# Kernel tuning notes

Measured on AMD Instinct MI355X. Metric: run time of the kernel, lower is better.

## Reference

```python
import math
import jax
import jax.numpy as jnp
from jax import lax

D_MODEL = 1024
BATCH = 2
SEQ = 8192
DEPTH = 2

GRID_W = 64
CTX_LEN = 256
EPS = 1e-6
F32 = jnp.float32

F_GROUPS = 4
F_GROUP_DIM = D_MODEL // 16
F_WIDTH = F_GROUPS * F_GROUP_DIM
DA_HEADS = 4
DA_QK_DIM = D_MODEL // 16
DA_V_DIM = 2 * DA_QK_DIM
DA_QK_WIDTH = DA_HEADS * 2 * DA_QK_DIM
DA_WIDTH = DA_HEADS * DA_V_DIM
ATT_SCALE = DA_QK_DIM ** -0.5
QBLOCK = 128
ROPE_BASE = 10000.0
CV_WIDTH = D_MODEL // 4
CONV_TAPS = 31
POOL_WINDOWS = (2, 4, 8, 16)
P_GROUP_DIM = D_MODEL // 16
P_WIDTH = len(POOL_WINDOWS) * P_GROUP_DIM
N_BRANCH = 4
D_FF = ((8 * D_MODEL // 3 + 127) // 128) * 128
FFN_TAPS = 3

OFF_F = 0
OFF_Q = OFF_F + F_WIDTH
OFF_K = OFF_Q + DA_QK_WIDTH
OFF_V = OFF_K + DA_QK_WIDTH
OFF_C = OFF_V + DA_WIDTH
OFF_P = OFF_C + 2 * CV_WIDTH
OFF_G = OFF_P + P_WIDTH
IN_WIDTH = OFF_G + N_BRANCH * D_MODEL


def rmsnorm(x, g):
    xf = x.astype(F32)
    y = xf * lax.rsqrt(jnp.mean(xf * xf, axis=-1, keepdims=True) + EPS)
    return (y * g.astype(F32)).astype(x.dtype)


def layernorm(x, g, b):
    xf = x.astype(F32)
    mu = jnp.mean(xf, axis=-1, keepdims=True)
    var = jnp.mean(jnp.square(xf - mu), axis=-1, keepdims=True)
    return ((xf - mu) * lax.rsqrt(var + EPS) * g.astype(F32) + b.astype(F32)).astype(x.dtype)


def dwconv(x, w, b):
    taps = w.shape[0]
    pad = (taps - 1) // 2
    y = lax.conv_general_dilated(x, w[:, None, :].astype(x.dtype), (1,), [(pad, taps - 1 - pad)],
                                 dimension_numbers=('NWC', 'WIO', 'NWC'),
                                 feature_group_count=x.shape[-1])
    return y + b


def axial_tables(rows, dtype):
    nf = DA_QK_DIM // 4
    inv = ROPE_BASE ** (-jnp.arange(nf, dtype=F32) / nf)
    r = jnp.repeat(jnp.arange(rows, dtype=F32), GRID_W)
    col = jnp.tile(jnp.arange(GRID_W, dtype=F32), rows)
    ar = r[:, None] * inv
    ac = col[:, None] * inv
    sh = (rows * GRID_W, 1, 1, nf)
    return (jnp.cos(ar).reshape(sh).astype(dtype), jnp.sin(ar).reshape(sh).astype(dtype),
            jnp.cos(ac).reshape(sh).astype(dtype), jnp.sin(ac).reshape(sh).astype(dtype))


def rot_half(x, cos, sin):
    m = x.shape[-1] // 2
    x1, x2 = x[..., :m], x[..., m:]
    return jnp.concatenate([x1 * cos - x2 * sin, x2 * cos + x1 * sin], axis=-1)


def axial_rope(x, rope):
    cos_r, sin_r, cos_c, sin_c = rope
    n = x.shape[-1] // 2
    return jnp.concatenate([rot_half(x[..., :n], cos_r, sin_r), rot_half(x[..., n:], cos_c, sin_c)], axis=-1)


def diff_attention(q, k, v, lam):
    b, lq = q.shape[0], q.shape[1]
    nb = lq // QBLOCK
    qb = (q * ATT_SCALE).reshape(b, nb, QBLOCK, DA_HEADS, 2, DA_QK_DIM).swapaxes(0, 1)

    def block(qi):
        s = jnp.einsum('bqhmd,bkhmd->bhmqk', qi, k).astype(F32)
        pr = jax.nn.softmax(s, axis=-1)
        w = pr[:, :, 0] - lam * pr[:, :, 1]
        return jnp.einsum('bhqk,bkhd->bqhd', w.astype(v.dtype), v)

    o = lax.map(block, qb)
    return o.swapaxes(0, 1).reshape(b, lq, DA_HEADS, DA_V_DIM)


def fourier_mix(u):
    b, l, _ = u.shape
    ug = u.astype(F32).reshape(b, l, F_GROUPS, F_GROUP_DIM)
    y = jnp.real(jnp.fft.fft2(ug, axes=(1, 3), norm='ortho'))
    return y.reshape(b, l, F_WIDTH).astype(u.dtype)


def conformer_conv(u, dw_w, dw_b, ln_g, ln_b):
    a, gt = jnp.split(u, 2, axis=-1)
    z = a * jax.nn.sigmoid(gt)
    z = dwconv(z, dw_w, dw_b)
    z = layernorm(z, ln_g, ln_b)
    return jax.nn.silu(z)


def multiscale_pool(u, pool_w, pool_scale):
    b, l, _ = u.shape
    uf = u.astype(F32)
    csum = jnp.concatenate([jnp.zeros((b, 1, P_WIDTH), F32), jnp.cumsum(uf, axis=1)], axis=1)
    t = jnp.arange(l)
    means = []
    for g, win in enumerate(POOL_WINDOWS):
        lo = jnp.clip(t - win // 2, 0, l - 1)
        hi = jnp.clip(t + win - win // 2 - 1, 0, l - 1)
        cs = csum[..., g * P_GROUP_DIM:(g + 1) * P_GROUP_DIM]
        cnt = (hi - lo + 1).astype(F32)[None, :, None]
        means.append((cs[:, hi + 1] - cs[:, lo]) / cnt)
    d = (jnp.concatenate(means, axis=-1) - uf).astype(u.dtype)
    d = d.reshape(b, l, len(POOL_WINDOWS), P_GROUP_DIM)
    y = jnp.einsum('blgc,gcd->blgd', d, pool_w).reshape(b, l, P_WIDTH)
    return y * pool_scale


def token_mixer(p, k_ctx, v_ctx, rope, lam, lam_init, subln_g, conv_dw_w, conv_dw_b, conv_ln_g, conv_ln_b,
                pool_w, pool_scale, wo_f, wo_a, wo_c, wo_p, w_out):
    b, l, _ = p.shape
    u_f = p[..., OFF_F:OFF_Q]
    q = p[..., OFF_Q:OFF_K].reshape(b, l, DA_HEADS, 2, DA_QK_DIM)
    k = p[..., OFF_K:OFF_V].reshape(b, l, DA_HEADS, 2, DA_QK_DIM)
    v = p[..., OFF_V:OFF_C].reshape(b, l, DA_HEADS, DA_V_DIM)
    u_c = p[..., OFF_C:OFF_P]
    u_p = p[..., OFF_P:OFF_G]
    gates = jax.nn.sigmoid(p[..., OFF_G:].astype(F32)).astype(p.dtype).reshape(b, l, N_BRANCH, D_MODEL)
    if rope is None:
        keys, vals = k, v
    else:
        q = axial_rope(q, rope)
        keys = jnp.concatenate([k_ctx, axial_rope(k, rope)], axis=1)
        vals = jnp.concatenate([v_ctx, v], axis=1)
    o_a = diff_attention(q, keys, vals, lam)
    o_a = (rmsnorm(o_a, subln_g) * (1.0 - lam_init)).reshape(b, l, DA_WIDTH)
    y = (gates[:, :, 0] * (fourier_mix(u_f) @ wo_f)
         + gates[:, :, 1] * (o_a @ wo_a)
         + gates[:, :, 2] * (conformer_conv(u_c, conv_dw_w, conv_dw_b, conv_ln_g, conv_ln_b) @ wo_c)
         + gates[:, :, 3] * (multiscale_pool(u_p, pool_w, pool_scale) @ wo_p))
    return y @ w_out


def conv_ffn(h, w_up, dw_w, dw_b, w_down):
    val, gt = jnp.split(h @ w_up, 2, axis=-1)
    gt = jax.nn.gelu(dwconv(gt, dw_w, dw_b), approximate=False)
    return (val * gt) @ w_down


def setup_inputs(seed: int = 0) -> dict:
    key = jax.random.key(seed)
    ks = jax.random.split(key, 30)

    def nrm(i, shape, s):
        return jax.random.normal(ks[i], shape, F32) * s

    L, D = DEPTH, D_MODEL
    return {
        "x": nrm(0, (BATCH, SEQ, D), 1.0),
        "c": nrm(1, (BATCH, D), 1.0),
        "ctx": nrm(2, (BATCH, CTX_LEN, D), 1.0),
        "c_ctx": nrm(3, (D,), 1.0),
        "norm1_g": 1.0 + nrm(4, (L, D), 0.02),
        "norm2_g": 1.0 + nrm(5, (L, D), 0.02),
        "ada_w": nrm(6, (L, D, 6 * D), 0.5 * D ** -0.5),
        "ada_b": nrm(7, (L, 6 * D), 0.02),
        "w_in": nrm(8, (L, D, IN_WIDTH), D ** -0.5),
        "lam_q1": nrm(9, (L, DA_QK_DIM), 0.1),
        "lam_k1": nrm(10, (L, DA_QK_DIM), 0.1),
        "lam_q2": nrm(11, (L, DA_QK_DIM), 0.1),
        "lam_k2": nrm(12, (L, DA_QK_DIM), 0.1),
        "subln_g": 1.0 + nrm(13, (L, DA_V_DIM), 0.02),
        "conv_dw_w": nrm(14, (L, CONV_TAPS, CV_WIDTH), CONV_TAPS ** -0.5),
        "conv_dw_b": nrm(15, (L, CV_WIDTH), 0.02),
        "conv_ln_g": 1.0 + nrm(16, (L, CV_WIDTH), 0.02),
        "conv_ln_b": nrm(17, (L, CV_WIDTH), 0.02),
        "pool_w": nrm(18, (L, len(POOL_WINDOWS), P_GROUP_DIM, P_GROUP_DIM), P_GROUP_DIM ** -0.5),
        "pool_scale": 1.0 + nrm(19, (L, P_WIDTH), 0.02),
        "wo_f": nrm(20, (L, F_WIDTH, D), F_WIDTH ** -0.5),
        "wo_a": nrm(21, (L, DA_WIDTH, D), DA_WIDTH ** -0.5),
        "wo_c": nrm(22, (L, CV_WIDTH, D), CV_WIDTH ** -0.5),
        "wo_p": nrm(23, (L, P_WIDTH, D), P_WIDTH ** -0.5),
        "w_out": nrm(24, (L, D, D), D ** -0.5),
        "w_up": nrm(25, (L, D, 2 * D_FF), D ** -0.5),
        "ffn_dw_w": nrm(26, (L, FFN_TAPS, D_FF), FFN_TAPS ** -0.5),
        "ffn_dw_b": nrm(27, (L, D_FF), 0.02),
        "w_down": nrm(28, (L, D_FF, D), D_FF ** -0.5),
        "final_g": 1.0 + nrm(29, (D,), 0.02),
    }


def reference(x, c, ctx, c_ctx, norm1_g, norm2_g, ada_w, ada_b, w_in, lam_q1, lam_k1, lam_q2, lam_k2,
              subln_g, conv_dw_w, conv_dw_b, conv_ln_g, conv_ln_b, pool_w, pool_scale, wo_f, wo_a, wo_c,
              wo_p, w_out, w_up, ffn_dw_w, ffn_dw_b, w_down, final_g):
    b = x.shape[0]
    n_ctx = ctx.shape[1]
    rows = x.shape[1] // GRID_W
    rope = axial_tables(rows, x.dtype)
    for l in range(DEPTH):
        last = l == DEPTH - 1
        lam_init = 0.8 - 0.6 * math.exp(-0.3 * l)
        lam = (jnp.exp(jnp.sum(lam_q1[l].astype(F32) * lam_k1[l].astype(F32)))
               - jnp.exp(jnp.sum(lam_q2[l].astype(F32) * lam_k2[l].astype(F32))) + lam_init)
        mod_x = (jax.nn.silu(c) @ ada_w[l] + ada_b[l])[:, None, :]
        mod_c = (jax.nn.silu(c_ctx) @ ada_w[l] + ada_b[l])[None, None, :]
        sh1, sc1, g1, sh2, sc2, g2 = jnp.split(mod_x, 6, axis=-1)
        csh1, csc1, cg1, csh2, csc2, cg2 = jnp.split(mod_c, 6, axis=-1)

        hc = rmsnorm(ctx, norm1_g[l]) * (1.0 + csc1) + csh1
        if last:
            kv_c = hc @ w_in[l][:, OFF_K:OFF_C]
        else:
            pc = hc @ w_in[l]
            kv_c = pc[..., OFF_K:OFF_C]
        k_c = kv_c[..., :DA_QK_WIDTH].reshape(b, n_ctx, DA_HEADS, 2, DA_QK_DIM)
        v_c = kv_c[..., DA_QK_WIDTH:].reshape(b, n_ctx, DA_HEADS, DA_V_DIM)

        hx = rmsnorm(x, norm1_g[l]) * (1.0 + sc1) + sh1
        x = x + g1 * token_mixer(hx @ w_in[l], k_c, v_c, rope, lam, lam_init, subln_g[l], conv_dw_w[l],
                                 conv_dw_b[l], conv_ln_g[l], conv_ln_b[l], pool_w[l], pool_scale[l],
                                 wo_f[l], wo_a[l], wo_c[l], wo_p[l], w_out[l])
        hx2 = rmsnorm(x, norm2_g[l]) * (1.0 + sc2) + sh2
        x = x + g2 * conv_ffn(hx2, w_up[l], ffn_dw_w[l], ffn_dw_b[l], w_down[l])

        if not last:
            ctx = ctx + cg1 * token_mixer(pc, None, None, None, lam, lam_init, subln_g[l], conv_dw_w[l],
                                          conv_dw_b[l], conv_ln_g[l], conv_ln_b[l], pool_w[l], pool_scale[l],
                                          wo_f[l], wo_a[l], wo_c[l], wo_p[l], w_out[l])
            hc2 = rmsnorm(ctx, norm2_g[l]) * (1.0 + csc2) + csh2
            ctx = ctx + cg2 * conv_ffn(hc2, w_up[l], ffn_dw_w[l], ffn_dw_b[l], w_down[l])
    return rmsnorm(x, final_g)
```

## Files before the change

### kernel.hip

```cpp
#include <hip/hip_runtime.h>
#include <cstdio>
#include <cstdint>

#define LAS __attribute__((address_space(3)))
#define GAS __attribute__((address_space(1)))
typedef unsigned short bf16_t;
typedef short bf16x8 __attribute__((ext_vector_type(8)));
typedef short s16x4 __attribute__((ext_vector_type(4)));
typedef float f32x2 __attribute__((ext_vector_type(2)));
typedef float f32x4 __attribute__((ext_vector_type(4)));
typedef float f32x16 __attribute__((ext_vector_type(16)));
typedef unsigned u32x2 __attribute__((ext_vector_type(2)));
typedef unsigned u32x4 __attribute__((ext_vector_type(4)));

#ifndef ATT_V
#define ATT_V 2
#endif
#ifndef MK_N_LAUNCHES
#define MK_N_LAUNCHES 1
#endif

constexpr int DM = 1024, SEQ = 8192, NBATCH = 2, CTXL = 256;
constexpr int ML = NBATCH * SEQ;
constexpr int MC = NBATCH * CTXL;
// ... 183 lines not shown
#pragma unroll
        for (int ai = 0; ai < 2; ++ai)
#pragma unroll
            for (int m = 0; m < 4; ++m) { const size_t ro = (size_t)(ai * 128 + wr * 64 + m * 16 + fr) * 1024 + col0;
#pragma unroll
                for (int bj = 0; bj < 2; ++bj)
#pragma unroll
                    for (int n = 0; n < 2; ++n) { const size_t off = ro + bj * 128 + n * 16; const f32x4 b = *(const f32x4*)(base + off); *(f32x4*)(out + off) = b + gv[bj][n] * acc[ai][bj][m][n]; } }
    }
};

struct EpiVal {
    static constexpr bool PERM = true, AFTER_DRAIN = false, RESCALE = false;
    const bf16_t* GT; bf16_t* H; const float* dww; const float* dwb;
    __device__ __forceinline__ void operator()(const f32x4 (&acc)[2][2][4][2], const Unit& u, int wr, int wc, int fr, int fq) const {
        const int pm = u.pm; const bool lat = pm < 64; const int R0 = pm * 256, t0 = lat ? (R0 & 8191) : 0, L = lat ? 8192 : 256;
        const int rl = wr * 64 + fr;
#pragma unroll
        for (int bj = 0; bj < 2; ++bj) { const int col = u.pn * 256 + bj * 128 + wc * 32 + 8 * fq;
            f32x4 w0[2], w1[2], w2[2], bb[2];
#pragma unroll
            for (int n = 0; n < 2; ++n) { w0[n] = *(const f32x4*)(dww + col + 4 * n); w1[n] = *(const f32x4*)(dww + 2816 + col + 4 * n); w2[n] = *(const f32x4*)(dww + 5632 + col + 4 * n); bb[n] = *(const f32x4*)(dwb + col + 4 * n); }
#pragma unroll
            for (int ai = 0; ai < 2; ++ai)
#pragma unroll
                for (int m = 0; m < 4; ++m) { const int rr = ai * 128 + m * 16 + rl, t = t0 + rr; const bf16_t* gp = GT + (size_t)(R0 + rr) * 2816 + col;
                    u32x4 gm = {0u, 0u, 0u, 0u}, gq = {0u, 0u, 0u, 0u}; const u32x4 g0 = *(const u32x4*)gp;
                    if (t > 0) gm = *(const u32x4*)(gp - 2816);
                    if (t < L - 1) gq = *(const u32x4*)(gp + 2816);
                    f32x4 o[2];
#pragma unroll
                    for (int n = 0; n < 2; ++n) { f32x4 c;
#pragma unroll
                        for (int j = 0; j < 4; ++j) { const int e = 4 * n + j; const unsigned wm = gm[e >> 1], wz = g0[e >> 1], wp = gq[e >> 1];
                            const float xm = (e & 1) ? __uint_as_float(wm & 0xffff0000u) : __uint_as_float(wm << 16), xz = (e & 1) ? __uint_as_float(wz & 0xffff0000u) : __uint_as_float(wz << 16),
                                        xp = (e & 1) ? __uint_as_float(wp & 0xffff0000u) : __uint_as_float(wp << 16);
                            c[j] = w0[n][j] * xm + w1[n][j] * xz + w2[n][j] * xp + bb[n][j]; }
                        const f32x2 ga = gelu_pk((f32x2){c[0], c[1]}), gb = gelu_pk((f32x2){c[2], c[3]});
                        const f32x4 v = acc[ai][bj][m][n]; o[n] = (f32x4){v[0] * ga.x, v[1] * ga.y, v[2] * gb.x, v[3] * gb.y}; }
                    *(u32x4*)(H + (size_t)(R0 + rr) * 2816 + col) = pack8(o[0], o[1]); }
        }
    }
};

struct EpiBranch {
    static constexpr bool PERM = true, AFTER_DRAIN = false, RESCALE = true;
    const unsigned char* G; bf16_t* Y;
    __device__ __forceinline__ void rescale(f32x4 (&acc)[2][2][4][2], const Unit& u, int t, int wr, int wc, int fr, int fq) const {
        const int bp = (t == 4) ? 0 : (t == 12) ? 1 : 2;
        const __amdgpu_buffer_rsrc_t rs = __builtin_amdgcn_make_buffer_rsrc((void*)G, 0, MT * 4096, 0x00020000);
        const int voff = (u.pm * 256 + wr * 64 + fr) * 4096 + u.pn * 256 + wc * 32 + 8 * fq;
#pragma unroll
        for (int ai = 0; ai < 2; ++ai)
#pragma unroll
            for (int m = 0; m < 4; ++m) {
#pragma unroll
                for (int bj = 0; bj < 2; ++bj) { const int so = (ai * 128 + m * 16) * 4096 + bj * 128 + bp * 1024;
                    const u32x2 p = __builtin_bit_cast(u32x2, __builtin_amdgcn_raw_buffer_load_b64(rs, voff, so, 0)), q = __builtin_bit_cast(u32x2, __builtin_amdgcn_raw_buffer_load_b64(rs, voff, so + 1024, 0));
#pragma unroll
                    for (int n = 0; n < 2; ++n) { const unsigned pw = n ? p.y : p.x, qw = n ? q.y : q.x;
#pragma unroll
                        for (int j = 0; j < 4; ++j) acc[ai][bj][m][n][j] *= (float)((pw >> (8 * j)) & 255u) * __builtin_amdgcn_rcpf((float)((qw >> (8 * j)) & 255u)); } }
                asm volatile("" ::: "memory"); }
// ... 317 lines not shown
#pragma unroll
    for (int i = 0; i < 8; ++i) { const int row = i * 4 + (lane >> 4), ch = lane & 15; const u32x4 v = *(const u32x4*)(stg + row * 128 + ch * 8);
      if constexpr (VAR & 16) { asm volatile("" :: "v"(v.x), "v"(v.y), "v"(v.z), "v"(v.w)); } else *(u32x4*)(Ob + (long)(qw * QBLK + row) * LDO + ch * 8) = v; }
  }
  __syncthreads();
#undef LOADK
#undef LOADV
#undef WRITEK
#undef WRITEV
#undef VMW
#undef QKT
#undef PSM
#undef FSM
#undef PV
#undef RESC
}
#undef KSWZ
#undef SBAR
}
namespace att2 {
using att::crow; using att::v_st; using att::v_rd_base; using att::v_rd_off;
constexpr int NW = 8, QBLK = 32, KVBLK = 64, LDQ = 512, LDO = KCAT, SHM_K = 16384, SHM_V = 16384;
constexpr float THRL = 8.0f;
typedef short v4i16_t __attribute__((ext_vector_type(4)));
typedef __attribute__((address_space(3))) const char* lds_cptr;
typedef __attribute__((address_space(3))) char* lds_ptr;
#define SBAR() __builtin_amdgcn_sched_barrier(0)
#define KSWZ(row, colB) ((row) * 256 + ((colB) ^ (((row) & 7) << 4)))
__device__ __forceinline__ s16x4 vtr(lds_cptr p) { return __builtin_bit_cast(s16x4, __builtin_amdgcn_ds_read_tr16_b64_v4i16((__attribute__((address_space(3))) v4i16_t*)p)); }
__device__ __forceinline__ bf16x8 ldk(lds_cptr p) { return *(const __attribute__((address_space(3))) bf16x8*)p; }
#define MF(D, A, B, C) do { if constexpr (VAR & 4) { asm volatile("" : "+v"(D)); } else D = __builtin_amdgcn_mfma_f32_32x32x16_bf16(A, B, C, 0, 0, 0); } while (0)
#define VF(L, H) (bf16x8){L[0], L[1], L[2], L[3], H[0], H[1], H[2], H[3]}

template <int VAR>
__device__ __forceinline__ void attn_unit(const bf16_t* __restrict__ Qb, const bf16_t* __restrict__ Kh, const bf16_t* __restrict__ Vh, int nkeys,
                                          bf16_t* __restrict__ Ob, float lam, float osc, const float* __restrict__ sg, char* lds, const int tid) {
  const int wid = __builtin_amdgcn_readfirstlane(tid >> 6), lane = tid & 63, r32 = lane & 31, hi = lane >> 5;
  const int comp = wid >> 2, qw = wid & 3, kcol = comp * 128;
  const lds_ptr L3 = (lds_ptr)(unsigned)(uintptr_t)lds;
  float* ws = (float*)(lds + 2 * SHM_K + 3 * SHM_V) + wid * 64; float* li_l = ws; float* al_l = ws + 32;
  float mhat = 0.f, l_reg = 0.f; f32x16 o[4] = {}; bf16x8 qr[4]; f32x16 negm = {};
  const bf16_t* Qw = Qb + (long)(qw * QBLK + r32) * LDQ + comp * 64 + hi * 8;
#pragma unroll
  for (int d0 = 0; d0 < 4; ++d0) qr[d0] = *reinterpret_cast<const bf16x8*>(Qw + d0 * 16);
  const int sr = tid >> 4, sc = (tid & 15) * 8;
  const lds_ptr kw0 = L3 + KSWZ(sr, sc * 2), kw1 = L3 + KSWZ(32 + sr, sc * 2), vw0 = L3 + 2 * SHM_K + v_st(sr, sc), vw1 = L3 + 2 * SHM_K + v_st(32 + sr, sc);
  lds_cptr kq[4];
#pragma unroll
  for (int d0 = 0; d0 < 4; ++d0) kq[d0] = L3 + r32 * 256 + ((kcol + d0 * 32 + hi * 16) ^ ((r32 & 7) << 4));
  const lds_cptr vp0 = L3 + 2 * SHM_K + v_rd_base(lane);
  bf16x8 sk0 = {}, sk1 = {}, sv0 = {}, sv1 = {};
#define LOADK(t) do { if constexpr (!(VAR & 8)) { sk0 = *reinterpret_cast<const bf16x8*>(&Kh[(long)((t) * KVBLK + sr) * LDQ + sc]); sk1 = *reinterpret_cast<const bf16x8*>(&Kh[(long)((t) * KVBLK + 32 + sr) * LDQ + sc]); } } while (0)
#define LOADV(t) do { if constexpr (!(VAR & 8)) { sv0 = *reinterpret_cast<const bf16x8*>(&Vh[(long)((t) * KVBLK + sr) * LDQ + sc]); sv1 = *reinterpret_cast<const bf16x8*>(&Vh[(long)((t) * KVBLK + 32 + sr) * LDQ + sc]); } } while (0)
#define WRITEK(slot) do { if constexpr (!(VAR & 8)) { *(__attribute__((address_space(3))) bf16x8*)(kw0 + (slot) * SHM_K) = sk0; *(__attribute__((address_space(3))) bf16x8*)(kw1 + (slot) * SHM_K) = sk1; } } while (0)
#define WRITEV(off) do { if constexpr (!(VAR & 8)) { *(__attribute__((address_space(3))) bf16x8*)(vw0 + (off)) = sv0; *(__attribute__((address_space(3))) bf16x8*)(vw1 + (off)) = sv1; } } while (0)
#define VMW() asm volatile("s_waitcnt vmcnt(0)" ::: "memory")
#define LB() do { if constexpr (!(VAR & 32)) __syncthreads(); } while (0)
  f32x16 pA0, pA1, pB0, pB1; u32x4 pw0 = {}, pw1 = {}, pw2 = {}, pw3 = {}; const int NT = nkeys / KVBLK; bool resc = false;
#define KF(KOFF, d0, half) ldk(kq[d0] + (KOFF) + 8192 * (half))
#define PKA(P, B, A0, A1) do { if constexpr (!(VAR & 1)) { A0 = cvt2bf(P[B + 0], P[B + 1]); A1 = cvt2bf(P[B + 2], P[B + 3]); sacc += P[B + 0]; sacc += P[B + 1]; sacc += P[B + 2]; sacc += P[B + 3]; } } while (0)
#define PKB(P, B, A0, A1, PW) do { if constexpr (!(VAR & 1)) { const unsigned b0_ = cvt2bf(P[B + 4], P[B + 5]), b1_ = cvt2bf(P[B + 6], P[B + 7]); \
    auto r0_ = __builtin_amdgcn_permlane32_swap(A0, b0_, false, false); auto r1_ = __builtin_amdgcn_permlane32_swap(A1, b1_, false, false); \
    PW = (u32x4){r0_[0], r1_[0], r0_[1], r1_[1]}; sacc += P[B + 4]; sacc += P[B + 5]; sacc += P[B + 6]; sacc += P[B + 7]; } } while (0)
#define H1(C0, C1, P0, P1, KOFF, FIN) do { \
    float sacc = 0.f; unsigned a0_ = 0, a1_ = 0; \
    bf16x8 f0 = KF(KOFF, 0, 0), f1 = KF(KOFF, 0, 1), f2 = KF(KOFF, 1, 0); SBAR(); \
    MF(C0, f0, qr[0], negm); { f0 = KF(KOFF, 1, 1); if (FIN) PKA(P0, 0, a0_, a1_); } SBAR(); \
    MF(C1, f1, qr[0], negm); { f1 = KF(KOFF, 2, 0); if (FIN) PKB(P0, 0, a0_, a1_, pw0); } SBAR(); \
    MF(C0, f2, qr[1], C0);   { f2 = KF(KOFF, 2, 1); if (FIN) PKA(P0, 8, a0_, a1_); } SBAR(); \
    MF(C1, f0, qr[1], C1);   { f0 = KF(KOFF, 3, 0); if (FIN) PKB(P0, 8, a0_, a1_, pw1); } SBAR(); \
    MF(C0, f1, qr[2], C0);   { f1 = KF(KOFF, 3, 1); if (FIN) PKA(P1, 0, a0_, a1_); } SBAR(); \
    MF(C1, f2, qr[2], C1);   { if (FIN) PKB(P1, 0, a0_, a1_, pw2); } SBAR(); \
    MF(C0, f0, qr[3], C0);   { if (FIN) PKA(P1, 8, a0_, a1_); } SBAR(); \
    MF(C1, f1, qr[3], C1);   { if (FIN) PKB(P1, 8, a0_, a1_, pw3); } SBAR(); \
    if (FIN) { auto rr_ = __builtin_amdgcn_permlane32_swap(__float_as_uint(sacc), __float_as_uint(sacc), false, false); l_reg += __uint_as_float(rr_[0]) + __uint_as_float(rr_[1]); } \
  } while (0)
#define VRD(VOFF, ks, d0, LO, HI) do { LO = vtr(vp0 + (VOFF) + v_rd_off(d0, ks, 0)); HI = vtr(vp0 + (VOFF) + v_rd_off(d0, ks, 1)); } while (0)
#define PAF(k) __builtin_bit_cast(bf16x8, pw##k)
#define MX3(a, b, c) ((VAR & 2) ? (a) : fmaxf(fmaxf((a), (b)), (c)))
#define EX(X, i) do { if constexpr (!(VAR & 2)) X[i] = __builtin_amdgcn_exp2f(X[i]); } while (0)
// ... 10 lines not shown
    resc = false; \
    if (FIRST || __builtin_expect(__any(rm > THRL), 0)) { const float dl = FIRST ? rm : fmaxf(rm, 0.f); mhat += dl; \
      _Pragma("unroll") for (int r = 0; r < 16; ++r) { C0[r] -= dl; C1[r] -= dl; } \
      _Pragma("unroll") for (int r = 0; r < 16; ++r) negm[r] = -mhat; \
      if (!(FIRST)) { const float f = __builtin_amdgcn_exp2f(-dl); l_reg *= f; if (hi == 0) al_l[r32] = f; resc = true; } } \
    SBAR(); \
    if (DOPV) { MF(o[1], PAF(1), VF(l2, h2), o[1]); VRD(VOFF, 2, 0, l2, h2); } EX(C0, 0); EX(C0, 1); EX(C0, 2); PIN2(C0, C1); SBAR(); \
    if (DOPV) { MF(o[2], PAF(1), VF(l0, h0), o[2]); VRD(VOFF, 2, 1, l0, h0); } EX(C0, 3); EX(C0, 4); EX(C0, 5); PIN2(C0, C1); SBAR(); \
    if (DOPV) { MF(o[3], PAF(1), VF(l1, h1), o[3]); VRD(VOFF, 2, 2, l1, h1); } EX(C0, 6); EX(C0, 7); EX(C0, 8); PIN2(C0, C1); SBAR(); \
    if (DOPV) { MF(o[0], PAF(2), VF(l2, h2), o[0]); VRD(VOFF, 2, 3, l2, h2); } EX(C0, 9); EX(C0, 10); EX(C0, 11); PIN2(C0, C1); SBAR(); \
    if (DOPV) { MF(o[1], PAF(2), VF(l0, h0), o[1]); VRD(VOFF, 3, 0, l0, h0); } EX(C0, 12); EX(C0, 13); EX(C0, 14); PIN2(C0, C1); SBAR(); \
    if (DOPV) { MF(o[2], PAF(2), VF(l1, h1), o[2]); VRD(VOFF, 3, 1, l1, h1); } EX(C0, 15); EX(C1, 0); EX(C1, 1); PIN2(C0, C1); SBAR(); \
    if (DOPV) { MF(o[3], PAF(2), VF(l2, h2), o[3]); VRD(VOFF, 3, 2, l2, h2); } EX(C1, 2); EX(C1, 3); EX(C1, 4); PIN2(C0, C1); SBAR(); \
    if (DOPV) { MF(o[0], PAF(3), VF(l0, h0), o[0]); VRD(VOFF, 3, 3, l0, h0); } EX(C1, 5); EX(C1, 6); EX(C1, 7); PIN2(C0, C1); SBAR(); \
    if (DOPV) { MF(o[1], PAF(3), VF(l1, h1), o[1]); } EX(C1, 8); EX(C1, 9); EX(C1, 10); PIN2(C0, C1); SBAR(); \
    if (DOPV) { MF(o[2], PAF(3), VF(l2, h2), o[2]); } EX(C1, 11); EX(C1, 12); EX(C1, 13); PIN2(C0, C1); SBAR(); \
    if (DOPV) { MF(o[3], PAF(3), VF(l0, h0), o[3]); } EX(C1, 14); EX(C1, 15); PIN2(C0, C1); SBAR(); \
    if (resc) { asm volatile("s_waitcnt lgkmcnt(0)" ::: "memory"); \
      _Pragma("unroll") for (int d = 0; d < 4; ++d) _Pragma("unroll") for (int r = 0; r < 16; ++r) o[d][r] *= al_l[crow(r, hi)]; } \
  } while (0)
#define PVONLY(VOFF) do { _Pragma("unroll") for (int ks = 0; ks < 4; ++ks) _Pragma("unroll") for (int d0 = 0; d0 < 4; ++d0) { s16x4 l_, h_; VRD(VOFF, ks, d0, l_, h_); \
      const bf16x8 pa_ = ks == 0 ? PAF(0) : ks == 1 ? PAF(1) : ks == 2 ? PAF(2) : PAF(3); MF(o[d0], pa_, VF(l_, h_), o[d0]); } } while (0)

  LOADK(0); VMW(); WRITEK(0); LOADK(1); LOADV(0);
  __syncthreads();
  if (comp == 1) __syncthreads();
  VMW(); WRITEK(1); WRITEV(0); SBAR();
  H1(pA0, pA1, pB0, pB1, 0, false);
  __syncthreads();
  LOADK(2); LOADV(1); SBAR();
  H2(pA0, pA1, 0, false, true);
  __syncthreads();
  int va = 0, vb = SHM_V, vc = 2 * SHM_V;
  for (int j = 1; j + 1 < NT; j += 2) {
    VMW(); WRITEK(0); WRITEV(vb); SBAR();
    H1(pB0, pB1, pA0, pA1, SHM_K, true);
    LB();
    LOADK(j + 2); LOADV(j + 1); SBAR();
    H2(pB0, pB1, va, true, false);
    LB();
    VMW(); WRITEK(1); WRITEV(vc); SBAR();
    H1(pA0, pA1, pB0, pB1, 0, true);
    LB();
    if (j + 3 < NT) LOADK(j + 3);
    LOADV(j + 2); SBAR();
    H2(pA0, pA1, vb, true, false);
    LB();
    { const int t = va; va = vc; vc = vb; vb = t; }
  }
  VMW(); WRITEV(vb); SBAR();
  H1(pB0, pB1, pA0, pA1, SHM_K, true);
  __syncthreads();
  H2(pB0, pB1, va, true, false);
  __syncthreads();
  { float sacc = 0.f; unsigned a0_ = 0, a1_ = 0;
    PKA(pB0, 0, a0_, a1_); PKB(pB0, 0, a0_, a1_, pw0); PKA(pB0, 8, a0_, a1_); PKB(pB0, 8, a0_, a1_, pw1); PKA(pB1, 0, a0_, a1_); PKB(pB1, 0, a0_, a1_, pw2); PKA(pB1, 8, a0_, a1_); PKB(pB1, 8, a0_, a1_, pw3);
    auto rr_ = __builtin_amdgcn_permlane32_swap(__float_as_uint(sacc), __float_as_uint(sacc), false, false); l_reg += __uint_as_float(rr_[0]) + __uint_as_float(rr_[1]); }
  SBAR(); PVONLY(vb);
  if (comp == 0) __syncthreads();
  if (hi == 0) li_l[r32] = l_reg; asm volatile("s_waitcnt lgkmcnt(0)" ::: "memory");
  float rli[16];
#pragma unroll
  for (int r = 0; r < 16; ++r) rli[r] = __builtin_amdgcn_rcpf(li_l[crow(r, hi)]);
  __syncthreads();
  float* XO = (float*)lds + qw * (32 * 128);
  if (comp == 1) {
#pragma unroll
    for (int r = 0; r < 16; ++r)
#pragma unroll
      for (int d0 = 0; d0 < 4; ++d0) XO[crow(r, hi) * 128 + d0 * 32 + r32] = o[d0][r] * rli[r];
  }
  __syncthreads();
  if (comp == 0) {
    float ss[16];
#pragma unroll
    for (int r = 0; r < 16; ++r) { float s = 0.f;
#pragma unroll
      for (int d0 = 0; d0 < 4; ++d0) { const float v = o[d0][r] * rli[r] - lam * XO[crow(r, hi) * 128 + d0 * 32 + r32]; o[d0][r] = v; s += v * v; }
      ss[r] = s; }
#pragma unroll
    for (int r = 0; r < 16; ++r) { float s = ss[r]; s += swz_xor<1>(s); s += swz_xor<2>(s); s += swz_xor<4>(s); s += swz_xor<8>(s); s += swz_xor<16>(s);
      ss[r] = osc / sqrtf(s * (1.0f / 128.0f) + EPS); }
    float gam[4];
#pragma unroll
    for (int d0 = 0; d0 < 4; ++d0) gam[d0] = sg[d0 * 32 + r32];
    asm volatile("s_waitcnt lgkmcnt(0)" ::: "memory");
    bf16_t* stg = (bf16_t*)XO;
#pragma unroll
    for (int r = 0; r < 16; ++r)
#pragma unroll
      for (int d0 = 0; d0 < 4; ++d0) stg[crow(r, hi) * 128 + d0 * 32 + r32] = (bf16_t)(cvt2bf(o[d0][r] * ss[r] * gam[d0], 0.f) & 0xffffu);
    asm volatile("s_waitcnt lgkmcnt(0)" ::: "memory");
#pragma unroll
    for (int i = 0; i < 8; ++i) { const int row = i * 4 + (lane >> 4), ch = lane & 15; const u32x4 v = *(const u32x4*)(stg + row * 128 + ch * 8);
      if constexpr (VAR & 16) { asm volatile("" :: "v"(v.x), "v"(v.y), "v"(v.z), "v"(v.w)); } else *(u32x4*)(Ob + (long)(qw * QBLK + row) * LDO + ch * 8) = v; }
  }
  __syncthreads();
#undef LOADK
#undef LOADV
#undef WRITEK
#undef WRITEV
#undef VMW
#undef LB
#undef KF
#undef PKA
#undef PKB
#undef H1
#undef VRD
#undef PAF
#undef MX3
#undef EX
#undef PIN2
#undef H2
#undef PVONLY
}
#undef SBAR
#undef KSWZ
#undef MF
#undef VF
}
typedef GAS unsigned gu32;
#define RLX_AGENT __ATOMIC_RELAXED, __HIP_MEMORY_SCOPE_AGENT
constexpr int PT_OFF = LDSCTL_OFF + 1024;
__device__ __forceinline__ unsigned long long ldptr(volatile LAS unsigned long long* PT, int i) {
    const unsigned long long v = PT[i];
    const unsigned lo = __builtin_amdgcn_readfirstlane((unsigned)v), hi = __builtin_amdgcn_readfirstlane((unsigned)(v >> 32));
// ... 57 lines not shown
            else XB_SPIN(xb_ld(&bar[XB_TOPGEN]) == tg, bar);
            __builtin_amdgcn_fence(__ATOMIC_ACQUIRE, "agent");
            xb_add(&bar[XB_XGEN(b.x)], 1u);
            asm volatile("s_waitcnt vmcnt(0)" ::: "memory");
        } else {
            XB_SPIN(xb_ld(&bar[XB_XGEN(b.x)]) == gen, bar);
            __builtin_amdgcn_fence(__ATOMIC_ACQUIRE, "agent");
            asm volatile("s_waitcnt vmcnt(0)" ::: "memory");
        }
    }
    __syncthreads();
}
__device__ __forceinline__ float wave_sum(float v) {
    v += swz_xor<1>(v); v += swz_xor<2>(v); v += swz_xor<4>(v); v += swz_xor<8>(v); v += swz_xor<16>(v);
    auto rr = __builtin_amdgcn_permlane32_swap(__float_as_uint(v), __float_as_uint(v), false, false);
    return __uint_as_float(rr[0]) + __uint_as_float(rr[1]);
}
__device__ __forceinline__ unsigned pk2(float lo, float hi) { return cvt2bf(lo, hi); }

template <int MAP  >
__device__ __forceinline__ void transpose_item(const float* W, int Nsrc, int coff, bf16_t* WT, int ldw, int koff, int nblk, LAS float* scr, int item, int lane) {
    const int kb = item / nblk, nb = item % nblk, k0 = 64 * kb, n0 = 32 * nb;
    const int nd = n0 + (lane & 31); const int scol = MAP ? in_map(nd) : nd + coff;
#pragma unroll 8
    for (int i = 0; i < 32; ++i) { const int kk = 2 * i + (lane >> 5); scr[kk * 33 + (lane & 31)] = W[(size_t)(k0 + kk) * Nsrc + scol]; }
    asm volatile("s_waitcnt lgkmcnt(0)" ::: "memory");
    const int c = lane & 7;
#pragma unroll
    for (int j = 0; j < 4; ++j) { const int n = (lane >> 3) + 8 * j; const LAS float* s = scr + (8 * c) * 33 + n;
        u32x4 o; o.x = pk2(s[0 * 33], s[1 * 33]); o.y = pk2(s[2 * 33], s[3 * 33]); o.z = pk2(s[4 * 33], s[5 * 33]); o.w = pk2(s[6 * 33], s[7 * 33]);
        *(u32x4*)(WT + (size_t)(n0 + n) * ldw + koff + k0 + 8 * c) = o; }
    asm volatile("s_waitcnt lgkmcnt(0)" ::: "memory");
}
struct WSrc { const float *w_in, *wo_f, *wo_a, *wo_c, *wo_p, *w_out, *w_up, *w_down; };
constexpr int IT_A = 16 * 208;
constexpr int IT_B0 = 4 * 32, IT_B1 = 8 * 32, IT_B2 = 4 * 32, IT_B3 = 4 * 32, IT_B4 = 16 * 32, IT_B5 = 16 * 88, IT_B6 = 16 * 88, IT_B7 = 44 * 32;
constexpr int IT_B = IT_B0 + IT_B1 + IT_B2 + IT_B3 + IT_B4 + IT_B5 + IT_B6 + IT_B7;
__device__ __forceinline__ void convert_A(const WSrc& S, unsigned char* ws, LAS float* scr, int gw, int NGW, int lane) {
    for (int it = gw; it < IT_A; it += NGW) transpose_item<1>(S.w_in, NIN, 0, (bf16_t*)(ws + WS_WA), 1024, 0, 208, scr, it, lane);
}
__device__ __forceinline__ void convert_B(const WSrc& S, unsigned char* ws, LAS float* scr, int gw, int NGW, int lane) {
    for (int it = gw; it < IT_B; it += NGW) { int r = it;
        if (r < IT_B0) { transpose_item<0>(S.wo_f, 1024, 0, (bf16_t*)(ws + WS_WCAT), KCAT, 0, 32, scr, r, lane); continue; } r -= IT_B0;
        if (r < IT_B1) { transpose_item<0>(S.wo_a, 1024, 0, (bf16_t*)(ws + WS_WCAT), KCAT, 256, 32, scr, r, lane); continue; } r -= IT_B1;
        if (r < IT_B2) { transpose_item<0>(S.wo_c, 1024, 0, (bf16_t*)(ws + WS_WCAT), KCAT, 768, 32, scr, r, lane); continue; } r -= IT_B2;
        if (r < IT_B3) { transpose_item<0>(S.wo_p, 1024, 0, (bf16_t*)(ws + WS_WCAT), KCAT, 1024, 32, scr, r, lane); continue; } r -= IT_B3;
        if (r < IT_B4) { transpose_item<0>(S.w_out, 1024, 0, (bf16_t*)(ws + WS_WOUT), 1024, 0, 32, scr, r, lane); continue; } r -= IT_B4;
        if (r < IT_B5) { transpose_item<0>(S.w_up, 2 * DFF, DFF, (bf16_t*)(ws + WS_WUPG), 1024, 0, 88, scr, r, lane); continue; } r -= IT_B5;
// ... 12 lines not shown
        const float* W = ada_w + (size_t)l * 1024 * 6144 + n;
        float a0 = 0.f, a1 = 0.f, a2 = 0.f;
        for (int k = wave * 128; k < wave * 128 + 128; k += 8) { float w[8];
#pragma unroll
            for (int i = 0; i < 8; ++i) w[i] = W[(size_t)(k + i) * 6144];
#pragma unroll
            for (int i = 0; i < 8; ++i) { a0 += sil[k + i] * w[i]; a1 += sil[1024 + k + i] * w[i]; a2 += sil[2048 + k + i] * w[i]; } }
        red[(wave * 3 + 0) * 64 + lane] = a0; red[(wave * 3 + 1) * 64 + lane] = a1; red[(wave * 3 + 2) * 64 + lane] = a2;
        __syncthreads();
        if (wave < 3) { float s = ada_b[l * 6144 + n];
#pragma unroll
            for (int w = 0; w < 8; ++w) s += red[(w * 3 + wave) * 64 + lane];
            MOD[(size_t)(l * 3 + wave) * 6144 + n] = s; }
        __syncthreads();
    }
}
__device__ __forceinline__ void tables_phase(float* ROPE, f32x2* TW, int gt, int NGT) {
    for (int i = gt; i < 192 * 16; i += NGT) { const int pos = i >> 4, f = i & 15; const float inv = powf(10000.0f, -(float)f / 16.0f); const float ang = (float)(pos < 128 ? pos : pos - 128) * inv;
        float s, c; sincosf(ang, &s, &c); ROPE[pos * 32 + f] = c; ROPE[pos * 32 + 16 + f] = s; }
    for (int i = gt; i < 8192; i += NGT) { float s, c; sincospif((float)i * (1.0f / 4096.0f), &s, &c); TW[i] = (f32x2){c, -s}; }
}

__device__ __forceinline__ void norm_phase(const float* src_lat, const float* src_ctx, int nrows, const float* gamma, const float* mod, int shoff, int scoff, bf16_t* HX, int gw, int NGW, int lane) {
    for (int m = gw; m < nrows; m += NGW) {
        const float* xr = m < ML ? src_lat + (size_t)m * DM : src_ctx + (size_t)(m - ML) * DM;
        const float* md = mod + (m < SEQ ? 0 : m < ML ? 1 : 2) * 6144;
        f32x4 v[4]; float s = 0.f;
#pragma unroll
        for (int j = 0; j < 4; ++j) { v[j] = ((const f32x4*)xr)[lane + 64 * j]; s += (v[j].x * v[j].x + v[j].y * v[j].y) + (v[j].z * v[j].z + v[j].w * v[j].w); }
        const float rstd = 1.0f / sqrtf(wave_sum(s) * (1.0f / DM) + EPS);
#pragma unroll
        for (int j = 0; j < 4; ++j) { const int col = 4 * lane + 256 * j;
            const f32x4 g = *(const f32x4*)(gamma + col), sc = *(const f32x4*)(md + scoff + col), sh = *(const f32x4*)(md + shoff + col);
            const f32x4 o = v[j] * rstd * g * (sc + 1.0f) + sh;
            u32x2 w; w.x = pk2(o.x, o.y); w.y = pk2(o.z, o.w); *(u32x2*)(HX + (size_t)m * DM + col) = w; }
    }
}
__device__ __forceinline__ void final_norm_phase(float* x, const float* gamma, int gw, int NGW, int lane) {
    for (int m = gw; m < ML; m += NGW) { f32x4* xr = (f32x4*)(x + (size_t)m * DM);
        f32x4 v[4]; float s = 0.f;
#pragma unroll
        for (int j = 0; j < 4; ++j) { v[j] = xr[lane + 64 * j]; s += (v[j].x * v[j].x + v[j].y * v[j].y) + (v[j].z * v[j].z + v[j].w * v[j].w); }
        const float rstd = 1.0f / sqrtf(wave_sum(s) * (1.0f / DM) + EPS);
#pragma unroll
        for (int j = 0; j < 4; ++j) { const f32x4 g = *(const f32x4*)(gamma + 4 * lane + 256 * j); xr[lane + 64 * j] = v[j] * rstd * g; }
    }
}

#define SWZ(row, colB) ((row) * 256 + ((colB) ^ (((row) & 7) << 4)))
__device__ __forceinline__ int crow_(int r, int hi) { return (r & 3) + 8 * (r >> 2) + 4 * hi; }
__device__ __forceinline__ bf16x8 pack_bf8(const float* v) { u32x4 w; w.x = pk2(v[0], v[1]); w.y = pk2(v[2], v[3]); w.z = pk2(v[4], v[5]); w.w = pk2(v[6], v[7]); return __builtin_bit_cast(bf16x8, w); }
__device__ __forceinline__ void fft1_phase(const bf16_t* UF, const f32x2* TW, unsigned* FA, LAS unsigned char* lds, int vcu, int G, int tid, int wave, int lane) {
    const int tr = wave >> 1, tc = wave & 1, r32 = lane & 31, hi = lane >> 5;
    bf16x8 aRe[8], aIm[8];
#pragma unroll
    for (int ks = 0; ks < 8; ++ks) { float cv[8], sv[8];
#pragma unroll
        for (int j = 0; j < 8; ++j) { const int idx = ((32 * tr + r32) * (16 * ks + 8 * hi + j)) & 127; float s, c; sincospif((float)idx * (1.0f / 64.0f), &s, &c); cv[j] = c; sv[j] = -s; }
        aRe[ks] = pack_bf8(cv); aIm[ks] = pack_bf8(sv); }
    for (int item = vcu; item < 512; item += G) {
        const int b = item >> 8, g = (item >> 6) & 3, l2 = item & 63;
#pragma unroll
        for (int i = 0; i < 2; ++i) { const int q = tid + 512 * i, l1 = q >> 3, c8 = (q & 7) * 8;
            const u32x4 v = *(const u32x4*)(UF + (size_t)(b * SEQ + 64 * l1 + l2) * 256 + g * 64 + c8);
#pragma unroll
            for (int e = 0; e < 8; ++e) { const unsigned w = v[e >> 1]; *(LAS bf16_t*)(lds + SWZ(c8 + e, l1 * 2)) = (bf16_t)((e & 1) ? (w >> 16) : (w & 0xffffu)); } }
        __syncthreads();
        f32x16 re = {}, im = {};
// ... 359 lines not shown
```

Measured before the change: 2.920 ms.

## Use direct global-to-LDS loads in attention and batch loads in norm/epilogue phases

The attention inner loop now streams K/V tiles with global_load_lds DMA into a three-slot K buffer, instead of loading into registers and writing LDS by hand. Barriers now wait on a partial vmcnt so the next tiles stay in flight. Separately, the ConvGLU epilogue, the weight transpose and both RMSNorm phases batch their global loads across several rows or iterations before computing, to raise memory-level parallelism. The gains are more overlap and fewer VGPR round trips, at the cost of more LDS, higher register pressure and fragile waitcnt accounting.

```diff
diff --git a/kernel.hip b/kernel.hip
--- a/kernel.hip
+++ b/kernel.hip
@@ -229,23 +229,32 @@
 #pragma unroll
             for (int n = 0; n < 2; ++n) { w0[n] = *(const f32x4*)(dww + col + 4 * n); w1[n] = *(const f32x4*)(dww + 2816 + col + 4 * n); w2[n] = *(const f32x4*)(dww + 5632 + col + 4 * n); bb[n] = *(const f32x4*)(dwb + col + 4 * n); }
 #pragma unroll
-            for (int ai = 0; ai < 2; ++ai)
-#pragma unroll
-                for (int m = 0; m < 4; ++m) { const int rr = ai * 128 + m * 16 + rl, t = t0 + rr; const bf16_t* gp = GT + (size_t)(R0 + rr) * 2816 + col;
-                    u32x4 gm = {0u, 0u, 0u, 0u}, gq = {0u, 0u, 0u, 0u}; const u32x4 g0 = *(const u32x4*)gp;
-                    if (t > 0) gm = *(const u32x4*)(gp - 2816);
-                    if (t < L - 1) gq = *(const u32x4*)(gp + 2816);
+            for (int ai = 0; ai < 2; ++ai) {
+#pragma unroll
+              for (int mh = 0; mh < 4; mh += 2) {
+                u32x4 gm[4], g0[4], gq[4];
+#pragma unroll
+                for (int m = mh; m < mh + 2; ++m) { const int rr = ai * 128 + m * 16 + rl, t = t0 + rr; const bf16_t* gp = GT + (size_t)(R0 + rr) * 2816 + col;
+                    gm[m] = (u32x4){0u, 0u, 0u, 0u}; gq[m] = (u32x4){0u, 0u, 0u, 0u}; g0[m] = *(const u32x4*)gp;
+                    if (t > 0) gm[m] = *(const u32x4*)(gp - 2816);
+                    if (t < L - 1) gq[m] = *(const u32x4*)(gp + 2816); }
+                asm volatile("" ::: "memory");
+#pragma unroll
+                for (int m = mh; m < mh + 2; ++m) { const int rr = ai * 128 + m * 16 + rl;
                     f32x4 o[2];
 #pragma unroll
                     for (int n = 0; n < 2; ++n) { f32x4 c;
 #pragma unroll
-                        for (int j = 0; j < 4; ++j) { const int e = 4 * n + j; const unsigned wm = gm[e >> 1], wz = g0[e >> 1], wp = gq[e >> 1];
+                        for (int j = 0; j < 4; ++j) { const int e = 4 * n + j; const unsigned wm = gm[m][e >> 1], wz = g0[m][e >> 1], wp = gq[m][e >> 1];
                             const float xm = (e & 1) ? __uint_as_float(wm & 0xffff0000u) : __uint_as_float(wm << 16), xz = (e & 1) ? __uint_as_float(wz & 0xffff0000u) : __uint_as_float(wz << 16),
                                         xp = (e & 1) ? __uint_as_float(wp & 0xffff0000u) : __uint_as_float(wp << 16);
                             c[j] = w0[n][j] * xm + w1[n][j] * xz + w2[n][j] * xp + bb[n][j]; }
                         const f32x2 ga = gelu_pk((f32x2){c[0], c[1]}), gb = gelu_pk((f32x2){c[2], c[3]});
                         const f32x4 v = acc[ai][bj][m][n]; o[n] = (f32x4){v[0] * ga.x, v[1] * ga.y, v[2] * gb.x, v[3] * gb.y}; }
                     *(u32x4*)(H + (size_t)(R0 + rr) * 2816 + col) = pack8(o[0], o[1]); }
+                asm volatile("" ::: "memory");
+              }
+            }
         }
     }
 };
@@ -609,6 +618,9 @@
 using att::crow; using att::v_st; using att::v_rd_base; using att::v_rd_off;
 constexpr int NW = 8, QBLK = 32, KVBLK = 64, LDQ = 512, LDO = KCAT, SHM_K = 16384, SHM_V = 16384;
 constexpr float THRL = 8.0f;
+#ifndef ATT_STAGGER
+#define ATT_STAGGER 1
+#endif
 typedef short v4i16_t __attribute__((ext_vector_type(4)));
 typedef __attribute__((address_space(3))) const char* lds_cptr;
 typedef __attribute__((address_space(3))) char* lds_ptr;
@@ -619,30 +631,34 @@
 #define MF(D, A, B, C) do { if constexpr (VAR & 4) { asm volatile("" : "+v"(D)); } else D = __builtin_amdgcn_mfma_f32_32x32x16_bf16(A, B, C, 0, 0, 0); } while (0)
 #define VF(L, H) (bf16x8){L[0], L[1], L[2], L[3], H[0], H[1], H[2], H[3]}
 
+__device__ __forceinline__ int vkey(int g) { const int s_ = g >> 5, kk = ((s_ >> 2) << 3) | ((g >> 2) & 7); return (kk & ~0xC) | ((kk & 4) << 1) | ((kk & 8) >> 1); }
 template <int VAR>
 __device__ __forceinline__ void attn_unit(const bf16_t* __restrict__ Qb, const bf16_t* __restrict__ Kh, const bf16_t* __restrict__ Vh, int nkeys,
                                           bf16_t* __restrict__ Ob, float lam, float osc, const float* __restrict__ sg, char* lds, const int tid) {
   const int wid = __builtin_amdgcn_readfirstlane(tid >> 6), lane = tid & 63, r32 = lane & 31, hi = lane >> 5;
   const int comp = wid >> 2, qw = wid & 3, kcol = comp * 128;
   const lds_ptr L3 = (lds_ptr)(unsigned)(uintptr_t)lds;
-  float* ws = (float*)(lds + 2 * SHM_K + 3 * SHM_V) + wid * 64; float* li_l = ws; float* al_l = ws + 32;
+  float* ws = (float*)(lds + 3 * SHM_K + 3 * SHM_V) + wid * 64; float* li_l = ws; float* al_l = ws + 32;
   float mhat = 0.f, l_reg = 0.f; f32x16 o[4] = {}; bf16x8 qr[4]; f32x16 negm = {};
   const bf16_t* Qw = Qb + (long)(qw * QBLK + r32) * LDQ + comp * 64 + hi * 8;
 #pragma unroll
   for (int d0 = 0; d0 < 4; ++d0) qr[d0] = *reinterpret_cast<const bf16x8*>(Qw + d0 * 16);
   const int sr = tid >> 4, sc = (tid & 15) * 8;
-  const lds_ptr kw0 = L3 + KSWZ(sr, sc * 2), kw1 = L3 + KSWZ(32 + sr, sc * 2), vw0 = L3 + 2 * SHM_K + v_st(sr, sc), vw1 = L3 + 2 * SHM_K + v_st(32 + sr, sc);
+  const int kr0 = 4 * wid + (lane >> 4), kr1 = kr0 + 32;
+  const bf16_t* ksrc0 = Kh + (long)kr0 * LDQ + (((lane & 15) ^ (kr0 & 7)) << 3); const bf16_t* ksrc1 = Kh + (long)kr1 * LDQ + (((lane & 15) ^ (kr1 & 7)) << 3);
+  const int g0_ = 64 * wid + lane, g1_ = g0_ + 512;
+  const int vk0 = vkey(g0_), vk1 = vkey(g1_);
+  const bf16_t* vsrc0 = Vh + (long)vk0 * LDQ + ((g0_ >> 5) & 3) * 32 + (g0_ & 3) * 8; const bf16_t* vsrc1 = Vh + (long)vk1 * LDQ + ((g1_ >> 5) & 3) * 32 + (g1_ & 3) * 8;
+  const unsigned kd0 = (unsigned)(uintptr_t)lds + wid * 1024, kd1 = kd0 + 8192, vd0 = (unsigned)(uintptr_t)lds + 3 * SHM_K + wid * 1024, vd1 = vd0 + 8192;
   lds_cptr kq[4];
 #pragma unroll
   for (int d0 = 0; d0 < 4; ++d0) kq[d0] = L3 + r32 * 256 + ((kcol + d0 * 32 + hi * 16) ^ ((r32 & 7) << 4));
-  const lds_cptr vp0 = L3 + 2 * SHM_K + v_rd_base(lane);
-  bf16x8 sk0 = {}, sk1 = {}, sv0 = {}, sv1 = {};
-#define LOADK(t) do { if constexpr (!(VAR & 8)) { sk0 = *reinterpret_cast<const bf16x8*>(&Kh[(long)((t) * KVBLK + sr) * LDQ + sc]); sk1 = *reinterpret_cast<const bf16x8*>(&Kh[(long)((t) * KVBLK + 32 + sr) * LDQ + sc]); } } while (0)
-#define LOADV(t) do { if constexpr (!(VAR & 8)) { sv0 = *reinterpret_cast<const bf16x8*>(&Vh[(long)((t) * KVBLK + sr) * LDQ + sc]); sv1 = *reinterpret_cast<const bf16x8*>(&Vh[(long)((t) * KVBLK + 32 + sr) * LDQ + sc]); } } while (0)
-#define WRITEK(slot) do { if constexpr (!(VAR & 8)) { *(__attribute__((address_space(3))) bf16x8*)(kw0 + (slot) * SHM_K) = sk0; *(__attribute__((address_space(3))) bf16x8*)(kw1 + (slot) * SHM_K) = sk1; } } while (0)
-#define WRITEV(off) do { if constexpr (!(VAR & 8)) { *(__attribute__((address_space(3))) bf16x8*)(vw0 + (off)) = sv0; *(__attribute__((address_space(3))) bf16x8*)(vw1 + (off)) = sv1; } } while (0)
+  const lds_cptr vp0 = L3 + 3 * SHM_K + v_rd_base(lane);
+#define GLDS(src, dst) __builtin_amdgcn_global_load_lds((const unsigned*)(src), (__attribute__((address_space(3))) unsigned*)(dst), 16, 0, 0)
+#define DMAK(t, slot) do { if constexpr (!(VAR & 8)) { GLDS(ksrc0 + (long)(t) * KVBLK * LDQ, (unsigned)__builtin_amdgcn_readfirstlane(kd0 + (slot) * SHM_K)); GLDS(ksrc1 + (long)(t) * KVBLK * LDQ, (unsigned)__builtin_amdgcn_readfirstlane(kd1 + (slot) * SHM_K)); } } while (0)
+#define DMAV(t, off) do { if constexpr (!(VAR & 8)) { GLDS(vsrc0 + (long)(t) * KVBLK * LDQ, (unsigned)__builtin_amdgcn_readfirstlane(vd0 + (off))); GLDS(vsrc1 + (long)(t) * KVBLK * LDQ, (unsigned)__builtin_amdgcn_readfirstlane(vd1 + (off))); } } while (0)
 #define VMW() asm volatile("s_waitcnt vmcnt(0)" ::: "memory")
-#define LB() do { if constexpr (!(VAR & 32)) __syncthreads(); } while (0)
+#define BARW(n) do { asm volatile("s_waitcnt vmcnt(" #n ") lgkmcnt(0)" ::: "memory"); __builtin_amdgcn_s_barrier(); asm volatile("" ::: "memory"); } while (0)
   f32x16 pA0, pA1, pB0, pB1; u32x4 pw0 = {}, pw1 = {}, pw2 = {}, pw3 = {}; const int NT = nkeys / KVBLK; bool resc = false;
 #define KF(KOFF, d0, half) ldk(kq[d0] + (KOFF) + 8192 * (half))
 #define PKA(P, B, A0, A1) do { if constexpr (!(VAR & 1)) { A0 = cvt2bf(P[B + 0], P[B + 1]); A1 = cvt2bf(P[B + 2], P[B + 3]); sacc += P[B + 0]; sacc += P[B + 1]; sacc += P[B + 2]; sacc += P[B + 3]; } } while (0)
@@ -699,42 +715,38 @@
 #define PVONLY(VOFF) do { _Pragma("unroll") for (int ks = 0; ks < 4; ++ks) _Pragma("unroll") for (int d0 = 0; d0 < 4; ++d0) { s16x4 l_, h_; VRD(VOFF, ks, d0, l_, h_); \
       const bf16x8 pa_ = ks == 0 ? PAF(0) : ks == 1 ? PAF(1) : ks == 2 ? PAF(2) : PAF(3); MF(o[d0], pa_, VF(l_, h_), o[d0]); } } while (0)
 
-  LOADK(0); VMW(); WRITEK(0); LOADK(1); LOADV(0);
-  __syncthreads();
-  if (comp == 1) __syncthreads();
-  VMW(); WRITEK(1); WRITEV(0); SBAR();
+  DMAK(0, 0); DMAK(1, 1); DMAV(0, 0);
+  BARW(0);
+  if (ATT_STAGGER && comp == 1) __builtin_amdgcn_s_barrier();
   H1(pA0, pA1, pB0, pB1, 0, false);
-  __syncthreads();
-  LOADK(2); LOADV(1); SBAR();
+  BARW(0);
+  DMAK(2, 2); DMAV(1, SHM_V); SBAR();
   H2(pA0, pA1, 0, false, true);
-  __syncthreads();
+  BARW(4);
   int va = 0, vb = SHM_V, vc = 2 * SHM_V;
   for (int j = 1; j + 1 < NT; j += 2) {
-    VMW(); WRITEK(0); WRITEV(vb); SBAR();
-    H1(pB0, pB1, pA0, pA1, SHM_K, true);
-    LB();
-    LOADK(j + 2); LOADV(j + 1); SBAR();
+    H1(pB0, pB1, pA0, pA1, vb, true);
+    BARW(0);
+    DMAK(j + 2, va >> 14); DMAV(j + 1, vc); SBAR();
     H2(pB0, pB1, va, true, false);
-    LB();
-    VMW(); WRITEK(1); WRITEV(vc); SBAR();
-    H1(pA0, pA1, pB0, pB1, 0, true);
-    LB();
-    if (j + 3 < NT) LOADK(j + 3);
-    LOADV(j + 2); SBAR();
+    BARW(4);
+    H1(pA0, pA1, pB0, pB1, vc, true);
+    BARW(0);
+    if (j + 3 < NT) DMAK(j + 3, vb >> 14);
+    DMAV(j + 2, va); SBAR();
     H2(pA0, pA1, vb, true, false);
-    LB();
+    BARW(4);
     { const int t = va; va = vc; vc = vb; vb = t; }
   }
-  VMW(); WRITEV(vb); SBAR();
-  H1(pB0, pB1, pA0, pA1, SHM_K, true);
-  __syncthreads();
+  H1(pB0, pB1, pA0, pA1, vb, true);
+  BARW(0);
   H2(pB0, pB1, va, true, false);
-  __syncthreads();
+  BARW(0);
   { float sacc = 0.f; unsigned a0_ = 0, a1_ = 0;
     PKA(pB0, 0, a0_, a1_); PKB(pB0, 0, a0_, a1_, pw0); PKA(pB0, 8, a0_, a1_); PKB(pB0, 8, a0_, a1_, pw1); PKA(pB1, 0, a0_, a1_); PKB(pB1, 0, a0_, a1_, pw2); PKA(pB1, 8, a0_, a1_); PKB(pB1, 8, a0_, a1_, pw3);
     auto rr_ = __builtin_amdgcn_permlane32_swap(__float_as_uint(sacc), __float_as_uint(sacc), false, false); l_reg += __uint_as_float(rr_[0]) + __uint_as_float(rr_[1]); }
   SBAR(); PVONLY(vb);
-  if (comp == 0) __syncthreads();
+  if (ATT_STAGGER && comp == 0) { asm volatile("s_waitcnt lgkmcnt(0)" ::: "memory"); __builtin_amdgcn_s_barrier(); }
   if (hi == 0) li_l[r32] = l_reg; asm volatile("s_waitcnt lgkmcnt(0)" ::: "memory");
   float rli[16];
 #pragma unroll
@@ -773,12 +785,11 @@
       if constexpr (VAR & 16) { asm volatile("" :: "v"(v.x), "v"(v.y), "v"(v.z), "v"(v.w)); } else *(u32x4*)(Ob + (long)(qw * QBLK + row) * LDO + ch * 8) = v; }
   }
   __syncthreads();
-#undef LOADK
-#undef LOADV
-#undef WRITEK
-#undef WRITEV
+#undef GLDS
+#undef DMAK
+#undef DMAV
 #undef VMW
-#undef LB
+#undef BARW
 #undef KF
 #undef PKA
 #undef PKB
@@ -882,8 +893,11 @@
 __device__ __forceinline__ void transpose_item(const float* W, int Nsrc, int coff, bf16_t* WT, int ldw, int koff, int nblk, LAS float* scr, int item, int lane) {
     const int kb = item / nblk, nb = item % nblk, k0 = 64 * kb, n0 = 32 * nb;
     const int nd = n0 + (lane & 31); const int scol = MAP ? in_map(nd) : nd + coff;
-#pragma unroll 8
-    for (int i = 0; i < 32; ++i) { const int kk = 2 * i + (lane >> 5); scr[kk * 33 + (lane & 31)] = W[(size_t)(k0 + kk) * Nsrc + scol]; }
+    float wv[32];
+#pragma unroll
+    for (int i = 0; i < 32; ++i) wv[i] = W[(size_t)(k0 + 2 * i + (lane >> 5)) * Nsrc + scol];
+#pragma unroll
+    for (int i = 0; i < 32; ++i) scr[(2 * i + (lane >> 5)) * 33 + (lane & 31)] = wv[i];
     asm volatile("s_waitcnt lgkmcnt(0)" ::: "memory");
     const int c = lane & 7;
 #pragma unroll
@@ -942,28 +956,40 @@
 }
 
 __device__ __forceinline__ void norm_phase(const float* src_lat, const float* src_ctx, int nrows, const float* gamma, const float* mod, int shoff, int scoff, bf16_t* HX, int gw, int NGW, int lane) {
-    for (int m = gw; m < nrows; m += NGW) {
-        const float* xr = m < ML ? src_lat + (size_t)m * DM : src_ctx + (size_t)(m - ML) * DM;
-        const float* md = mod + (m < SEQ ? 0 : m < ML ? 1 : 2) * 6144;
-        f32x4 v[4]; float s = 0.f;
-#pragma unroll
-        for (int j = 0; j < 4; ++j) { v[j] = ((const f32x4*)xr)[lane + 64 * j]; s += (v[j].x * v[j].x + v[j].y * v[j].y) + (v[j].z * v[j].z + v[j].w * v[j].w); }
-        const float rstd = 1.0f / sqrtf(wave_sum(s) * (1.0f / DM) + EPS);
-#pragma unroll
-        for (int j = 0; j < 4; ++j) { const int col = 4 * lane + 256 * j;
-            const f32x4 g = *(const f32x4*)(gamma + col), sc = *(const f32x4*)(md + scoff + col), sh = *(const f32x4*)(md + shoff + col);
-            const f32x4 o = v[j] * rstd * g * (sc + 1.0f) + sh;
-            u32x2 w; w.x = pk2(o.x, o.y); w.y = pk2(o.z, o.w); *(u32x2*)(HX + (size_t)m * DM + col) = w; }
+    for (int m0 = gw; m0 < nrows; m0 += 4 * NGW) {
+        f32x4 v[4][4]; float s[4];
+#pragma unroll
+        for (int u = 0; u < 4; ++u) { const int m = m0 + u * NGW; s[u] = 0.f;
+            if (m < nrows) { const float* xr = m < ML ? src_lat + (size_t)m * DM : src_ctx + (size_t)(m - ML) * DM;
+#pragma unroll
+                for (int j = 0; j < 4; ++j) v[u][j] = ((const f32x4*)xr)[lane + 64 * j]; } }
+#pragma unroll
+        for (int u = 0; u < 4; ++u) { const int m = m0 + u * NGW; if (m < nrows) {
+#pragma unroll
+            for (int j = 0; j < 4; ++j) s[u] += (v[u][j].x * v[u][j].x + v[u][j].y * v[u][j].y) + (v[u][j].z * v[u][j].z + v[u][j].w * v[u][j].w);
+            const float rstd = 1.0f / sqrtf(wave_sum(s[u]) * (1.0f / DM) + EPS);
+            const float* md = mod + (m < SEQ ? 0 : m < ML ? 1 : 2) * 6144;
+#pragma unroll
+            for (int j = 0; j < 4; ++j) { const int col = 4 * lane + 256 * j;
+                const f32x4 g = *(const f32x4*)(gamma + col), sc = *(const f32x4*)(md + scoff + col), sh = *(const f32x4*)(md + shoff + col);
+                const f32x4 o = v[u][j] * rstd * g * (sc + 1.0f) + sh;
+                u32x2 w; w.x = pk2(o.x, o.y); w.y = pk2(o.z, o.w); *(u32x2*)(HX + (size_t)m * DM + col) = w; } } }
     }
 }
 __device__ __forceinline__ void final_norm_phase(float* x, const float* gamma, int gw, int NGW, int lane) {
-    for (int m = gw; m < ML; m += NGW) { f32x4* xr = (f32x4*)(x + (size_t)m * DM);
-        f32x4 v[4]; float s = 0.f;
-#pragma unroll
-        for (int j = 0; j < 4; ++j) { v[j] = xr[lane + 64 * j]; s += (v[j].x * v[j].x + v[j].y * v[j].y) + (v[j].z * v[j].z + v[j].w * v[j].w); }
-        const float rstd = 1.0f / sqrtf(wave_sum(s) * (1.0f / DM) + EPS);
-#pragma unroll
-        for (int j = 0; j < 4; ++j) { const f32x4 g = *(const f32x4*)(gamma + 4 * lane + 256 * j); xr[lane + 64 * j] = v[j] * rstd * g; }
+    for (int m0 = gw; m0 < ML; m0 += 4 * NGW) {
+        f32x4 v[4][4];
+#pragma unroll
+        for (int u = 0; u < 4; ++u) { const int m = m0 + u * NGW; if (m < ML) {
+#pragma unroll
+            for (int j = 0; j < 4; ++j) v[u][j] = ((const f32x4*)(x + (size_t)m * DM))[lane + 64 * j]; } }
+#pragma unroll
+        for (int u = 0; u < 4; ++u) { const int m = m0 + u * NGW; if (m < ML) { float s = 0.f;
+#pragma unroll
+            for (int j = 0; j < 4; ++j) s += (v[u][j].x * v[u][j].x + v[u][j].y * v[u][j].y) + (v[u][j].z * v[u][j].z + v[u][j].w * v[u][j].w);
+            const float rstd = 1.0f / sqrtf(wave_sum(s) * (1.0f / DM) + EPS);
+#pragma unroll
+            for (int j = 0; j < 4; ++j) { const f32x4 g = *(const f32x4*)(gamma + 4 * lane + 256 * j); ((f32x4*)(x + (size_t)m * DM))[lane + 64 * j] = v[u][j] * rstd * g; } } }
     }
 }
 
```

Measured after the change: 2.819 ms. -3.5%, faster.
